# Kernel optimization log

Hardware: AMD Instinct MI355X
Metric: run time of the kernel (lower is better)

The kernel has to match this reference:

```python
"""Hybrid parallel-branch backbone for a flow-matching generator over latent tokens.

Inputs:
  x     (BATCH, SEQ, D_MODEL)      noisy latent tokens (flattened grid, row = t // GRID_W, col = t % GRID_W)
  c     (BATCH, D_MODEL)           per-sample conditioning vector (timestep + pooled condition)
  ctx   (BATCH, CTX_LEN, D_MODEL)  context tokens, an un-noised prefix passing through the same layers
  c_ctx (D_MODEL,)                 learned constant modulation vector for the context tokens
  per-layer weights stacked along a leading DEPTH axis
Output:
  (BATCH, SEQ, D_MODEL) latent stream after DEPTH layers.

Each layer: adaLN modulation -> one combined input projection -> two parallel token mixers
(A: GQA with per-head q/k RMSNorm and 2-D axial rotary, latent queries read [ctx keys ; latent keys]
in one softmax; B: multi-scale centred pooling mixer) each multiplied by its own SiLU gate path,
projected to D_MODEL, merged by per-channel sigmoid gates, one output projection, then
DeepNorm post-LayerNorm residual x <- LN(alpha * x + gate * y).
"""
import jax, jax.numpy as jnp
from jax import lax

D_MODEL = 1024
BATCH = 2
SEQ = 16384
DEPTH = 4

GRID_W = 64
CTX_LEN = 256
HEAD_DIM = 128
N_Q_HEADS = D_MODEL // HEAD_DIM
N_KV_HEADS = 2
GROUP = N_Q_HEADS // N_KV_HEADS
ATTN_WIDTH = N_Q_HEADS * HEAD_DIM
KV_WIDTH = N_KV_HEADS * HEAD_DIM
POOL_WIDTH = D_MODEL // 2
POOL_WINDOWS = (2, 4, 8, 16)
N_POOL_GROUPS = 4
POOL_GROUP = POOL_WIDTH // N_POOL_GROUPS
N_IN = 2 * ATTN_WIDTH + 2 * KV_WIDTH + 2 * POOL_WIDTH + 2 * D_MODEL
Q_BLOCK = 128
ROPE_THETA = 10000.0
ROT_AXIS = HEAD_DIM // 2
N_FREQ = ROT_AXIS // 2
EPS = 1e-6
ALPHA = (2 * DEPTH) ** 0.25
BETA = (8 * DEPTH) ** -0.25


def rms_norm(x, g):
    xf = x.astype(jnp.float32)
    y = xf * lax.rsqrt(jnp.mean(xf * xf, axis=-1, keepdims=True) + EPS)
    return (y * g.astype(jnp.float32)).astype(x.dtype)


def layer_norm(x, g, b):
    xf = x.astype(jnp.float32)
    mu = jnp.mean(xf, axis=-1, keepdims=True)
    var = jnp.mean(jnp.square(xf - mu), axis=-1, keepdims=True)
    y = (xf - mu) * lax.rsqrt(var + EPS)
    return (y * g.astype(jnp.float32) + b.astype(jnp.float32)).astype(x.dtype)


def rope_tables(L):
    t = jnp.arange(L, dtype=jnp.int32)
    row = (t // GRID_W).astype(jnp.float32)
    col = (t % GRID_W).astype(jnp.float32)
    inv_freq = 1.0 / (ROPE_THETA ** (jnp.arange(N_FREQ, dtype=jnp.float32) / N_FREQ))
    ang = jnp.stack([row[:, None] * inv_freq[None, :], col[:, None] * inv_freq[None, :]], axis=1)
    return jnp.cos(ang), jnp.sin(ang)


def apply_rope(x, cos, sin):
    xf = x.astype(jnp.float32).reshape(x.shape[:-1] + (2, 2, N_FREQ))
    x1 = xf[..., 0, :]
    x2 = xf[..., 1, :]
    out = jnp.stack([x1 * cos - x2 * sin, x1 * sin + x2 * cos], axis=-2)
    return out.reshape(x.shape).astype(x.dtype)


def split_in(h):
    sizes = (ATTN_WIDTH, KV_WIDTH, KV_WIDTH, ATTN_WIDTH, POOL_WIDTH, POOL_WIDTH, D_MODEL, D_MODEL)
    outs = []
    o = 0
    for s in sizes:
        outs.append(h[..., o:o + s])
        o += s
    return outs


def heads(q, k, v, q_g, k_g):
    B, L = q.shape[0], q.shape[1]
    q = rms_norm(q.reshape(B, L, N_KV_HEADS, GROUP, HEAD_DIM), q_g).transpose(0, 2, 3, 1, 4)
    k = rms_norm(k.reshape(B, L, N_KV_HEADS, HEAD_DIM), k_g).transpose(0, 2, 1, 3)
    v = v.reshape(B, L, N_KV_HEADS, HEAD_DIM).transpose(0, 2, 1, 3)
    return q, k, v


def attend(q, k, v):
    s = jnp.einsum('bgrqd,bgkd->bgrqk', q * (HEAD_DIM ** -0.5), k).astype(jnp.float32)
    p = jax.nn.softmax(s, axis=-1).astype(v.dtype)
    return jnp.einsum('bgrqk,bgkd->bgrqd', p, v)


def latent_attention(q, k_all, v_all):
    B, G, R, L, hd = q.shape
    nb = L // Q_BLOCK
    qb = q.reshape(B, G, R, nb, Q_BLOCK, hd).transpose(3, 0, 1, 2, 4, 5)
    ob = lax.map(lambda qblk: attend(qblk, k_all, v_all), qb)
    return ob.transpose(1, 0, 4, 2, 3, 5).reshape(B, L, G * R * hd)


def context_attention(q, k, v):
    B, G, R, T, hd = q.shape
    return attend(q, k, v).transpose(0, 3, 1, 2, 4).reshape(B, T, G * R * hd)


def window_mean(x, w):
    B, L, C = x.shape
    a = w // 2
    b = w - a
    xf = x.astype(jnp.float32)
    xp = jnp.pad(xf, ((0, 0), (a, b), (0, 0)))
    cs = jnp.concatenate([jnp.zeros((B, 1, C), jnp.float32), jnp.cumsum(xp, axis=1)], axis=1)
    s = cs[:, w:w + L] - cs[:, :L]
    t = jnp.arange(L, dtype=jnp.int32)
    cnt = (jnp.minimum(t + b, L) - jnp.maximum(t - a, 0)).astype(jnp.float32)
    return (s / cnt[None, :, None]).astype(x.dtype)


def pool_mixer(xb, w_pool, pool_scale):
    B, L, _ = xb.shape
    parts = []
    for gi, w in enumerate(POOL_WINDOWS):
        xg = xb[..., gi * POOL_GROUP:(gi + 1) * POOL_GROUP]
        parts.append(window_mean(xg, w) - xg)
    m = jnp.stack(parts, axis=2)
    y = jnp.einsum('blgc,gcd->blgd', m, w_pool).reshape(B, L, POOL_WIDTH)
    return y * pool_scale


def merge(o_attn, z_attn, p_pool, z_pool, g_attn, g_pool, w_br_a, w_br_b, w_out):
    ya = (o_attn * jax.nn.silu(z_attn)) @ w_br_a
    yb = (p_pool * jax.nn.silu(z_pool)) @ w_br_b
    y = jax.nn.sigmoid(g_attn) * ya + jax.nn.sigmoid(g_pool) * yb
    return y @ w_out


def layer(x, cx, c, c_ctx, cos, sin, w_mod, b_mod, w_in, q_g, k_g, w_pool, pool_scale,
          w_br_a, w_br_b, w_out, ln_g, ln_b, update_ctx):
    mod = jax.nn.silu(c) @ w_mod + b_mod
    mod_c = jax.nn.silu(c_ctx) @ w_mod + b_mod
    shift, scale, gate = mod[:, None, :D_MODEL], mod[:, None, D_MODEL:2 * D_MODEL], mod[:, None, 2 * D_MODEL:]
    shift_c, scale_c, gate_c = mod_c[:D_MODEL], mod_c[D_MODEL:2 * D_MODEL], mod_c[2 * D_MODEL:]
    u = x * (1.0 + scale) + shift
    uc = cx * (1.0 + scale_c) + shift_c

    q, k, v, za, xb, zb, ga, gb = split_in(u @ w_in)
    qc_, kc_, vc_, zac, xbc, zbc, gac, gbc = split_in(uc @ w_in)

    q, k, v = heads(q, k, v, q_g, k_g)
    q = apply_rope(q, cos, sin)
    k = apply_rope(k, cos, sin)
    qc, kc, vc = heads(qc_, kc_, vc_, q_g, k_g)

    k_all = jnp.concatenate([kc, k], axis=2)
    v_all = jnp.concatenate([vc, v], axis=2)
    o_lat = latent_attention(q, k_all, v_all)
    p_lat = pool_mixer(xb, w_pool, pool_scale)
    y_lat = merge(o_lat, za, p_lat, zb, ga, gb, w_br_a, w_br_b, w_out)
    x_new = layer_norm(ALPHA * x + gate * y_lat, ln_g, ln_b)

    if update_ctx:
        o_ctx = context_attention(qc, kc, vc)
        p_ctx = pool_mixer(xbc, w_pool, pool_scale)
        y_ctx = merge(o_ctx, zac, p_ctx, zbc, gac, gbc, w_br_a, w_br_b, w_out)
        cx = layer_norm(ALPHA * cx + gate_c * y_ctx, ln_g, ln_b)
    return x_new, cx


def setup_inputs(seed: int = 0) -> dict:
    key = jax.random.key(seed)
    ks = jax.random.split(key, 18)
    f32 = jnp.float32
    n = lambda k, s: jax.random.normal(k, s, f32)
    w_in = n(ks[6], (DEPTH, D_MODEL, N_IN)) * D_MODEL ** -0.5
    v_lo = ATTN_WIDTH + KV_WIDTH
    w_in = w_in.at[:, :, v_lo:v_lo + KV_WIDTH].multiply(BETA)
    return {
        "x": n(ks[0], (BATCH, SEQ, D_MODEL)),
        "c": n(ks[1], (BATCH, D_MODEL)),
        "ctx": n(ks[2], (BATCH, CTX_LEN, D_MODEL)),
        "c_ctx": n(ks[3], (D_MODEL,)),
        "w_mod": n(ks[4], (DEPTH, D_MODEL, 3 * D_MODEL)) * 0.5 * D_MODEL ** -0.5,
        "b_mod": n(ks[5], (DEPTH, 3 * D_MODEL)) * 0.01,
        "w_in": w_in,
        "q_norm": 1.0 + 0.02 * n(ks[7], (DEPTH, HEAD_DIM)),
        "k_norm": 1.0 + 0.02 * n(ks[8], (DEPTH, HEAD_DIM)),
        "w_pool": n(ks[9], (DEPTH, N_POOL_GROUPS, POOL_GROUP, POOL_GROUP)) * POOL_GROUP ** -0.5,
        "pool_scale": 1.0 + 0.1 * n(ks[10], (DEPTH, POOL_WIDTH)),
        "w_br_a": n(ks[11], (DEPTH, ATTN_WIDTH, D_MODEL)) * BETA * ATTN_WIDTH ** -0.5,
        "w_br_b": n(ks[12], (DEPTH, POOL_WIDTH, D_MODEL)) * BETA * POOL_WIDTH ** -0.5,
        "w_out": n(ks[13], (DEPTH, D_MODEL, D_MODEL)) * BETA * D_MODEL ** -0.5,
        "ln_g": 1.0 + 0.02 * n(ks[14], (DEPTH, D_MODEL)),
        "ln_b": 0.02 * n(ks[15], (DEPTH, D_MODEL)),
    }


def reference(x, c, ctx, c_ctx, w_mod, b_mod, w_in, q_norm, k_norm, w_pool, pool_scale,
              w_br_a, w_br_b, w_out, ln_g, ln_b):
    L = x.shape[1]
    cos, sin = rope_tables(L)
    cos = cos.astype(x.dtype)
    sin = sin.astype(x.dtype)
    cx = ctx
    for l in range(DEPTH):
        x, cx = layer(x, cx, c, c_ctx, cos, sin, w_mod[l], b_mod[l], w_in[l], q_norm[l], k_norm[l],
                      w_pool[l], pool_scale[l], w_br_a[l], w_br_b[l], w_out[l], ln_g[l], ln_b[l],
                      update_ctx=(l < DEPTH - 1))
    return x
```

## Files before the change

kernel.hip:

```cpp
#include <hip/hip_runtime.h>
#include <hip/hip_bf16.h>
#include <hip/hip_cooperative_groups.h>
#include <cstdio>
#include <cstdint>
namespace cg = cooperative_groups;

constexpr int DM = 1024, NBATCH = 2, SEQ = 16384, CTXL = 256, DEPTH = 4, HD = 128;
constexpr int TB = SEQ + CTXL;
constexpr int TROWS = NBATCH * TB;
constexpr int NIN = 5632;
constexpr float EPSV = 1e-6f;
constexpr float ALPHA_RES = 1.681792830507429f;
constexpr int NWAVES = 8, NTHREADS = 512;

constexpr size_t SZ_WIN = (size_t)NIN * DM * 2, SZ_WA = (size_t)DM * DM * 2, SZ_WB = (size_t)DM * 512 * 2, SZ_WO = SZ_WA, SZ_WP = (size_t)4 * 128 * 128 * 2;
constexpr size_t WS_WIN = 0;
constexpr size_t WS_WA = WS_WIN + DEPTH * SZ_WIN;
constexpr size_t WS_WB = WS_WA + DEPTH * SZ_WA;
constexpr size_t WS_WO = WS_WB + DEPTH * SZ_WB;
constexpr size_t WS_WP = WS_WO + DEPTH * SZ_WO;
constexpr size_t WS_MOD = WS_WP + DEPTH * SZ_WP;
constexpr size_t WS_ROPE = WS_MOD + (size_t)DEPTH * 3 * 3072 * 4;
constexpr size_t WS_CX = WS_ROPE + 2 * 256 * 32 * 4;
constexpr size_t WS_U = WS_CX + (size_t)512 * DM * 4;
// ... 246 lines not shown
            PG8_BAR; PG8_WAIT_L(0); PG8_MMA(0, 1, At, B1); PG8_BAR;
            PG8_LDA(At, 0, 1); PG8_STAGE(PG8_SA(0, 0), a2, voffA);
            PG8_BAR; PG8_WAIT_L(0); PG8_MMA(1, 0, At, B0); PG8_BAR; PG8_SCHED;
            PG8_STAGE(PG8_SB(0, 1), b2 + hstep, voffB);
            PG8_WAIT_V(6); PG8_BAR; PG8_MMA(1, 1, At, B1); PG8_BAR;
            PG8_LDB(B0, 1, 0); PG8_SCHED; PG8_LDA(At, 1, 0); PG8_STAGE(PG8_SA(0, 1), a2 + hstep, voffA);
            PG8_WAIT_L(8); PG8_BAR; PG8_WAIT_L(0); PG8_MMA(0, 0, At, B0); PG8_BAR; PG8_SCHED;
            PG8_LDB(B1, 1, 1); PG8_STAGE(PG8_SB(1, 0), b3, voffB);
            PG8_BAR; PG8_WAIT_L(0); PG8_MMA(0, 1, At, B1); PG8_BAR;
            PG8_LDA(At, 1, 1); PG8_STAGE(PG8_SA(1, 0), a3, voffA);
            PG8_BAR; PG8_WAIT_L(0); PG8_MMA(1, 0, At, B0); PG8_BAR; PG8_SCHED;
            PG8_STAGE(PG8_SB(1, 1), b3 + hstep, voffB);
            PG8_WAIT_V(6); PG8_BAR; PG8_MMA(1, 1, At, B1); PG8_BAR;
            }
        }
        if constexpr (ALIGN_EPI) { if (wr == 0) PG8_BAR; }
        if constexpr (!Epi::AFTER_DRAIN) { int l2 = __builtin_amdgcn_mbcnt_hi(~0u, __builtin_amdgcn_mbcnt_lo(~0u, 0u)); asm volatile("" : "+v"(l2));
            E(acc, cur, wr, wc, l2 & 15, l2 >> 4); S.done(cur); }
        if (!has_next) break;
#pragma unroll
        for (int a = 0; a < 2; ++a)
#pragma unroll
            for (int b = 0; b < 2; ++b)
#pragma unroll
                for (int m = 0; m < 4; ++m)
#pragma unroll
                    for (int n = 0; n < 2; ++n) acc[a][b][m][n] = (f32x4){0.f, 0.f, 0.f, 0.f};
        cur = nxt; cA = nA; cB = nB; ++ui;
        if constexpr (ALIGN_EPI) { if (wr == 1) PG8_BAR; }
    }
    PG8_WAIT_V(0);
    if constexpr (!ALIGN_EPI) { if (wr == 0) PG8_BAR; }
    PG8_BAR;
    if constexpr (Epi::AFTER_DRAIN) { E.fused(acc, cur, wr, wc, fr, fq, lds, wid, lane); S.done(cur); }
#undef PG8_SA
#undef PG8_SB
#undef PG8_STAGE
#undef PG8_LDA
#undef PG8_LDB
#undef PG8_MMA
#undef PG8_WAIT_V
#undef PG8_WAIT_L
#undef PG8_BAR
#undef PG8_SCHED
}
}
namespace att {
using bf16 = __hip_bfloat16;
constexpr int   D = 128, NW = 8, QBLK = 32, KVBLK = 64;
constexpr float SCALE = 0.088388347648318440f;
constexpr float THR = 8.f;
constexpr int SDEPTH = 1;
constexpr int LDQ = 1024, LDK = 256, LDO = 1024;
constexpr size_t SHM_V = KVBLK * D * 2, SHM_K = KVBLK * D * 2, SHM_ATTN = 2 * SHM_V + 2 * SHM_K + NW * 64 * 4;
using bf16x8 = __attribute__((ext_vector_type(8))) short;
using s16x4  = __attribute__((ext_vector_type(4))) short;
using f32x16 = __attribute__((ext_vector_type(16))) float;
using f32x8  = __attribute__((ext_vector_type(8))) float;
using u32x4  = __attribute__((ext_vector_type(4))) unsigned;
#define KSWZ(row, colB) ((row) * 256 + ((colB) ^ (((row) & 15) << 4)))
#define SBAR() __builtin_amdgcn_sched_barrier(0)
__device__ __forceinline__ int crow(int r, int hi) { return (r & 3) + 8 * (r >> 2) + 4 * hi; }
__device__ __forceinline__ unsigned cvtpk(float lo, float hi) { return pg8::cvt_pk_bf16(lo, hi); }
template <typename TIn> struct Stage;
template <> struct Stage<bf16>  { using T = bf16x8;
  __device__ static __forceinline__ T ld8(const bf16* p) { return *reinterpret_cast<const bf16x8*>(p); }
  __device__ static __forceinline__ bf16x8 tobf(T x) { return x; } };
template <> struct Stage<float> { using T = f32x8;
  __device__ static __forceinline__ T ld8(const float* p) { return *reinterpret_cast<const f32x8*>(p); }
  __device__ static __forceinline__ bf16x8 tobf(T x) {
    u32x4 w = {cvtpk(x[0], x[1]), cvtpk(x[2], x[3]), cvtpk(x[4], x[5]), cvtpk(x[6], x[7])}; return *reinterpret_cast<bf16x8*>(&w); } };

__device__ __forceinline__ void partialSM(f32x16& p0, f32x16& p1, float& m_reg, float& mn, float& alpha) {
  constexpr float C = SCALE * 1.4426950408889634f;
  float pmax = p0[0]; for (int r = 1; r < 16; ++r) pmax = fmaxf(pmax, p0[r]); for (int r = 0; r < 16; ++r) pmax = fmaxf(pmax, p1[r]);
  { auto rr = __builtin_amdgcn_permlane32_swap(__float_as_uint(pmax), __float_as_uint(pmax), false, false);
    pmax = fmaxf(__uint_as_float(rr[0]), __uint_as_float(rr[1])); }
  if (__builtin_expect(__all(pmax - m_reg <= THR / SCALE), 1)) { mn = m_reg; alpha = 1.f; }
  else { mn = fmaxf(m_reg, pmax); alpha = __builtin_amdgcn_exp2f((m_reg - mn) * C); m_reg = mn; }
  float mnC = -mn * C;
  for (int r = 0; r < 16; ++r) p0[r] = fmaf(p0[r], C, mnC); for (int r = 0; r < 16; ++r) p1[r] = fmaf(p1[r], C, mnC);
  for (int r = 0; r < 16; ++r) p0[r] = __builtin_amdgcn_exp2f(p0[r]);
}
__device__ __forceinline__ void finishSM(f32x16& p0, f32x16& p1, float alpha, float& l_reg, bf16x8& pa0, bf16x8& pa1, bf16x8& pa2, bf16x8& pa3) {
  for (int r = 0; r < 16; ++r) p1[r] = __builtin_amdgcn_exp2f(p1[r]);
  float ps = 0; for (int r = 0; r < 16; ++r) ps += p0[r]; for (int r = 0; r < 16; ++r) ps += p1[r];
  { auto rr = __builtin_amdgcn_permlane32_swap(__float_as_uint(ps), __float_as_uint(ps), false, false);
    ps = __uint_as_float(rr[0]) + __uint_as_float(rr[1]); }
  l_reg = l_reg * alpha + ps;
#define PK4(P, BASE, OUT) do { unsigned a0 = cvtpk(P[BASE + 0], P[BASE + 1]), a1 = cvtpk(P[BASE + 2], P[BASE + 3]);   \
    unsigned b0 = cvtpk(P[BASE + 4], P[BASE + 5]), b1 = cvtpk(P[BASE + 6], P[BASE + 7]);                              \
    auto r0 = __builtin_amdgcn_permlane32_swap(a0, b0, false, false); auto r1 = __builtin_amdgcn_permlane32_swap(a1, b1, false, false); \
    u32x4 w = {r0[0], r1[0], r0[1], r1[1]}; OUT = *reinterpret_cast<bf16x8*>(&w); } while (0)
  PK4(p0, 0, pa0); PK4(p0, 8, pa1); PK4(p1, 0, pa2); PK4(p1, 8, pa3);
#undef PK4
}
__device__ __forceinline__ void partialSM2(f32x16& p0, f32x16& p1, const float negBC) {
  constexpr float C = SCALE * 1.4426950408889634f;
  for (int r = 0; r < 16; ++r) p0[r] = fmaf(p0[r], C, negBC); for (int r = 0; r < 16; ++r) p1[r] = fmaf(p1[r], C, negBC);
  for (int r = 0; r < 16; ++r) p0[r] = __builtin_amdgcn_exp2f(p0[r]);
}
__device__ __forceinline__ void finishSM2(f32x16& p0, f32x16& p1, float& l_reg, bf16x8& pa0, bf16x8& pa1, bf16x8& pa2, bf16x8& pa3) {
  for (int r = 0; r < 16; ++r) p1[r] = __builtin_amdgcn_exp2f(p1[r]);
  float ps = 0; for (int r = 0; r < 16; ++r) ps += p0[r]; for (int r = 0; r < 16; ++r) ps += p1[r];
  l_reg += ps;
#define PK4(P, BASE, OUT) do { unsigned a0 = cvtpk(P[BASE + 0], P[BASE + 1]), a1 = cvtpk(P[BASE + 2], P[BASE + 3]);   \
    unsigned b0 = cvtpk(P[BASE + 4], P[BASE + 5]), b1 = cvtpk(P[BASE + 6], P[BASE + 7]);                              \
// ... 19 lines not shown
    p1 = __builtin_amdgcn_mfma_f32_32x32x16_bf16(b1, qr[0], cinit, 0, 0, 0); }
  for (int d0 = 1; d0 < 8; ++d0) { int cb = (d0 * 16 + hi * 8) * 2;
    bf16x8 b0 = *reinterpret_cast<const bf16x8*>((const char*)Ks + KSWZ(r32, cb));
    bf16x8 b1 = *reinterpret_cast<const bf16x8*>((const char*)Ks + KSWZ(32 + r32, cb));
    p0 = __builtin_amdgcn_mfma_f32_32x32x16_bf16(b0, qr[d0], p0, 0, 0, 0);
    p1 = __builtin_amdgcn_mfma_f32_32x32x16_bf16(b1, qr[d0], p1, 0, 0, 0); }
}
__device__ __forceinline__ int v_st(int k, int c) { const int kk = (k & ~0xC) | ((k & 4) << 1) | ((k & 8) >> 1); return ((kk >> 3) * 4 + (c >> 5)) * 512 + ((kk & 7) * 32 + (c & 31)) * 2; }
__device__ __forceinline__ int v_rd_base(int lane) { return ((lane & 3) << 3) | (((lane >> 2) & 3) << 6) | (((lane >> 4) & 1) << 5) | (((lane >> 5) & 1) << 8); }
constexpr int v_rd_off(int d0, int ks, int half) { return d0 * 512 + ks * 4096 + half * 2048; }
template <int OFF> __device__ __forceinline__ s16x4 tr_read(int vb) {
  s16x4 r; asm volatile("ds_read_b64_tr_b16 %0, %1 offset:%2" : "=&v"(r) : "v"(vb), "i"(OFF) : "memory"); return r;
}
template <int D0> __device__ __forceinline__ void pv_one(f32x16& od, int vb, bf16x8 pa0, bf16x8 pa1, bf16x8 pa2, bf16x8 pa3) {
  const s16x4 l0 = tr_read<v_rd_off(D0, 0, 0)>(vb), h0 = tr_read<v_rd_off(D0, 0, 1)>(vb), l1 = tr_read<v_rd_off(D0, 1, 0)>(vb), h1 = tr_read<v_rd_off(D0, 1, 1)>(vb);
  const s16x4 l2 = tr_read<v_rd_off(D0, 2, 0)>(vb), h2 = tr_read<v_rd_off(D0, 2, 1)>(vb), l3 = tr_read<v_rd_off(D0, 3, 0)>(vb), h3 = tr_read<v_rd_off(D0, 3, 1)>(vb);
  asm volatile("s_waitcnt lgkmcnt(0)" ::: "memory"); SBAR();
#define PK(L, H) (bf16x8){L[0], L[1], L[2], L[3], H[0], H[1], H[2], H[3]}
  od = __builtin_amdgcn_mfma_f32_32x32x16_bf16(pa0, PK(l0, h0), od, 0, 0, 0);
  od = __builtin_amdgcn_mfma_f32_32x32x16_bf16(pa1, PK(l1, h1), od, 0, 0, 0);
  od = __builtin_amdgcn_mfma_f32_32x32x16_bf16(pa2, PK(l2, h2), od, 0, 0, 0);
  od = __builtin_amdgcn_mfma_f32_32x32x16_bf16(pa3, PK(l3, h3), od, 0, 0, 0);
#undef PK
}
__device__ __forceinline__ void pv_d0(f32x16* o, int vb, bf16x8 pa0, bf16x8 pa1, bf16x8 pa2, bf16x8 pa3) {
  pv_one<0>(o[0], vb, pa0, pa1, pa2, pa3); pv_one<1>(o[1], vb, pa0, pa1, pa2, pa3); pv_one<2>(o[2], vb, pa0, pa1, pa2, pa3); pv_one<3>(o[3], vb, pa0, pa1, pa2, pa3);
}

__device__ __forceinline__ void finishSM4(f32x16& p0, f32x16& p1, float& l_reg, bf16x8& pa0, bf16x8& pa1, bf16x8& pa2, bf16x8& pa3) {
  for (int r = 0; r < 16; ++r) p1[r] = __builtin_amdgcn_exp2f(p1[r]);
  float ps = 0; for (int r = 0; r < 16; ++r) ps += p0[r]; for (int r = 0; r < 16; ++r) ps += p1[r];
  l_reg += ps;
#define PK8(P, BASE, OUT) do { u32x4 w = {cvtpk(P[BASE + 0], P[BASE + 1]), cvtpk(P[BASE + 2], P[BASE + 3]), cvtpk(P[BASE + 4], P[BASE + 5]), cvtpk(P[BASE + 6], P[BASE + 7])}; OUT = *reinterpret_cast<bf16x8*>(&w); } while (0)
  PK8(p0, 0, pa0); PK8(p0, 8, pa1); PK8(p1, 0, pa2); PK8(p1, 8, pa3);
#undef PK8
}
__device__ __forceinline__ int v_rd_base2(int lane) { return ((lane & 3) << 3) | (((lane >> 2) & 3) << 6) | (((lane >> 4) & 1) << 5) | (((lane >> 5) & 1) << 11); }
constexpr int v_rd_off2(int d0, int ks, int part) { return d0 * 512 + ks * 4096 + part * 256; }
template <int D0> __device__ __forceinline__ void pv_one2(f32x16& od, int vb, bf16x8 pa0, bf16x8 pa1, bf16x8 pa2, bf16x8 pa3) {
  const s16x4 l0 = tr_read<v_rd_off2(D0, 0, 0)>(vb), h0 = tr_read<v_rd_off2(D0, 0, 1)>(vb), l1 = tr_read<v_rd_off2(D0, 1, 0)>(vb), h1 = tr_read<v_rd_off2(D0, 1, 1)>(vb);
  const s16x4 l2 = tr_read<v_rd_off2(D0, 2, 0)>(vb), h2 = tr_read<v_rd_off2(D0, 2, 1)>(vb), l3 = tr_read<v_rd_off2(D0, 3, 0)>(vb), h3 = tr_read<v_rd_off2(D0, 3, 1)>(vb);
  asm volatile("s_waitcnt lgkmcnt(0)" ::: "memory"); SBAR();
#define PK(L, H) (bf16x8){L[0], L[1], L[2], L[3], H[0], H[1], H[2], H[3]}
  od = __builtin_amdgcn_mfma_f32_32x32x16_bf16(PK(l0, h0), pa0, od, 0, 0, 0);
  od = __builtin_amdgcn_mfma_f32_32x32x16_bf16(PK(l1, h1), pa1, od, 0, 0, 0);
  od = __builtin_amdgcn_mfma_f32_32x32x16_bf16(PK(l2, h2), pa2, od, 0, 0, 0);
  od = __builtin_amdgcn_mfma_f32_32x32x16_bf16(PK(l3, h3), pa3, od, 0, 0, 0);
#undef PK
}
__device__ __forceinline__ void pv_d02(f32x16* o, int vb, bf16x8 pa0, bf16x8 pa1, bf16x8 pa2, bf16x8 pa3) {
  pv_one2<0>(o[0], vb, pa0, pa1, pa2, pa3); pv_one2<1>(o[1], vb, pa0, pa1, pa2, pa3); pv_one2<2>(o[2], vb, pa0, pa1, pa2, pa3); pv_one2<3>(o[3], vb, pa0, pa1, pa2, pa3);
}
__device__ __forceinline__ void attn_dense_body(const bf16* Qb, const bf16* __restrict__ Kh, const bf16* __restrict__ Vh, const bf16* __restrict__ Zb,
                                                bf16* Ob, int seq, char* lds, const int wid_in, const float kmax) {
  using St = Stage<bf16>; using SQ = Stage<bf16>; using TQ = bf16;
  int lane = __builtin_amdgcn_mbcnt_hi(~0u, __builtin_amdgcn_mbcnt_lo(~0u, 0u)); asm volatile("" : "+v"(lane));
  const int wid = wid_in, tid = wid * 64 + lane, r32 = lane & 31, hi = lane >> 5;
  bf16* V_lds = (bf16*)lds; bf16* K_lds = (bf16*)(lds + 2 * SHM_V);
  float* ws = (float*)(lds + 2 * SHM_V + 2 * SHM_K) + wid * 64; float* li_l = ws; float* al_l = ws + 32;
  float l_reg = 0; f32x16 o[4] = {}; bf16x8 qr[8];
  const TQ* Qw = Qb + (long)(wid * QBLK + r32) * LDQ + hi * 8;
#pragma unroll
  for (int d0 = 0; d0 < 8; ++d0) qr[d0] = SQ::tobf(SQ::ld8(Qw + d0 * 16));
  float negBC;
  { float ss = 0.f;
#pragma unroll
    for (int d0 = 0; d0 < 8; ++d0)
#pragma unroll
      for (int e = 0; e < 8; ++e) { const float qv = __uint_as_float((unsigned)(unsigned short)qr[d0][e] << 16); ss = fmaf(qv, qv, ss); }
    auto rr = __builtin_amdgcn_permlane32_swap(__float_as_uint(ss), __float_as_uint(ss), false, false);
    ss = __uint_as_float(rr[0]) + __uint_as_float(rr[1]);
    negBC = -(sqrtf(ss) * kmax * (11.313708498984761f * 1.01f) + 0.07f); }
  f32x16 cinit; for (int r = 0; r < 16; ++r) cinit[r] = negBC;
  const int sr = tid >> 4, sc = (tid & 15) * 8, vst0 = v_st(sr, sc), vst1 = v_st(32 + sr, sc);
  const int vb0 = (int)(uintptr_t)V_lds + v_rd_base2(lane);
  struct { typename St::T vs0, vs1, ks0, ks1; } sr_[SDEPTH];
#define SLOAD(i, k0) do { sr_[i].vs0 = St::ld8(&Vh[(long)((k0) + sr) * LDK + sc]); sr_[i].vs1 = St::ld8(&Vh[(long)((k0) + 32 + sr) * LDK + sc]); \
    sr_[i].ks0 = St::ld8(&Kh[(long)((k0) + sr) * LDK + sc]); sr_[i].ks1 = St::ld8(&Kh[(long)((k0) + 32 + sr) * LDK + sc]); } while (0)
#define SWRITE(b, i) do { *(bf16x8*)((char*)V_lds + (b) * SHM_V + vst0) = St::tobf(sr_[i].vs0);          \
    *(bf16x8*)((char*)V_lds + (b) * SHM_V + vst1) = St::tobf(sr_[i].vs1); int kc = sc * 2;               \
    *(bf16x8*)((char*)K_lds + (b) * SHM_K + KSWZ(sr, kc)) = St::tobf(sr_[i].ks0);                       \
    *(bf16x8*)((char*)K_lds + (b) * SHM_K + KSWZ(32 + sr, kc)) = St::tobf(sr_[i].ks1); } while (0)
#define SWAIT() do { if constexpr (SDEPTH == 2) asm volatile("s_waitcnt vmcnt(4)" ::: "memory"); else asm volatile("s_waitcnt vmcnt(0)" ::: "memory"); } while (0)
#define RESC(a) do { if (__any((a) < 1.f)) { if (hi == 0) al_l[r32] = (a); asm volatile("s_waitcnt lgkmcnt(0)" ::: "memory"); \
    for (int d = 0; d < 4; ++d) for (int r = 0; r < 16; ++r) o[d][r] *= al_l[crow(r, hi)]; } } while (0)
  f32x16 pA0, pA1, pB0, pB1; bf16x8 pa0, pa1, pa2, pa3; const int NT = seq / KVBLK;
  constexpr int SE = 0, SO = SDEPTH - 1;
  SLOAD(SE, 0); asm volatile("s_waitcnt vmcnt(0)" ::: "memory"); SWRITE(0, SE); __syncthreads();
  qkt3(pA0, pA1, K_lds, qr, r32, hi, cinit); partialSM3(pA0);
  SLOAD(SO, KVBLK); if constexpr (SDEPTH == 2) { if (2 < NT) SLOAD(SE, 2 * KVBLK); }
  SWAIT(); SWRITE(1, SO); __syncthreads();
  for (int j = 1; j + 1 < NT; j += 2) {
    SBAR(); qkt3(pB0, pB1, (bf16*)((char*)K_lds + SHM_K), qr, r32, hi, cinit);
    finishSM4(pA0, pA1, l_reg, pa0, pa1, pa2, pa3); SBAR();
    SLOAD(SO, (j + SDEPTH) * KVBLK); SBAR();
    pv_d02(o, vb0, pa0, pa1, pa2, pa3); partialSM3(pB0);
    __syncthreads(); SWAIT(); SWRITE(0, SE);
    __syncthreads();
    SBAR(); qkt3(pA0, pA1, K_lds, qr, r32, hi, cinit);
    finishSM4(pB0, pB1, l_reg, pa0, pa1, pa2, pa3); SBAR();
    if (SDEPTH == 1 || j + 3 < NT) SLOAD(SE, (j + 1 + SDEPTH) * KVBLK); SBAR();
    pv_d02(o, vb0 + (int)SHM_V, pa0, pa1, pa2, pa3); partialSM3(pA0);
    __syncthreads(); SWAIT(); SWRITE(1, SO);
    __syncthreads();
  }
  SBAR(); qkt3(pB0, pB1, (bf16*)((char*)K_lds + SHM_K), qr, r32, hi, cinit);
  finishSM4(pA0, pA1, l_reg, pa0, pa1, pa2, pa3); SBAR();
  pv_d02(o, vb0, pa0, pa1, pa2, pa3); partialSM3(pB0);
  __syncthreads();
  finishSM4(pB0, pB1, l_reg, pa0, pa1, pa2, pa3); SBAR();
  pv_d02(o, vb0 + (int)SHM_V, pa0, pa1, pa2, pa3);
  { auto rr = __builtin_amdgcn_permlane32_swap(__float_as_uint(l_reg), __float_as_uint(l_reg), false, false); l_reg = __uint_as_float(rr[0]) + __uint_as_float(rr[1]); }
  const float rl = __builtin_amdgcn_rcpf(l_reg);
  { int lb = (wid * QBLK + r32) * LDO + 4 * hi; asm volatile("" : "+v"(lb));
    unsigned short* Ow = (unsigned short*)Ob + lb; const unsigned short* Zw = (const unsigned short*)Zb + lb;
#pragma unroll
    for (int d0 = 0; d0 < 4; ++d0)
#pragma unroll
      for (int g = 0; g < 4; ++g) { const int co = d0 * 32 + 8 * g; const unsigned long long zz = *(const unsigned long long*)(Zw + co);
        const float z0 = __uint_as_float((unsigned)(zz << 16)), z1 = __uint_as_float((unsigned)zz & 0xffff0000u), z2 = __uint_as_float((unsigned)(zz >> 32) << 16), z3 = __uint_as_float((unsigned)(zz >> 32) & 0xffff0000u);
        const unsigned w0 = cvtpk(o[d0][4 * g + 0] * rl * z0, o[d0][4 * g + 1] * rl * z1), w1 = cvtpk(o[d0][4 * g + 2] * rl * z2, o[d0][4 * g + 3] * rl * z3);
        *(unsigned long long*)(Ow + co) = (unsigned long long)w0 | ((unsigned long long)w1 << 32); } }
#undef SLOAD
#undef SWRITE
#undef SWAIT
#undef RESC
}
}

typedef unsigned short bf16_t;
typedef float f32x4 __attribute__((ext_vector_type(4)));
typedef unsigned u32x4 __attribute__((ext_vector_type(4)));
typedef unsigned u32x2v __attribute__((ext_vector_type(2)));
typedef short bf16x8v __attribute__((ext_vector_type(8)));
typedef float f32x16v __attribute__((ext_vector_type(16)));
#define LAS __attribute__((address_space(3)))
#define XB_TMO      128
#define XB_XCNT(j)  (256  + 64 * (j))
#define XB_XSUB(j)  (1280 + 64 * (j))
#define XB_XGEN(j)  (2304 + 64 * (j))
#define XB_TOP      3328
#define XB_TOPGEN   3392
#define XCD_BAR_WORDS 3456
#define XB_SPIN_CAP (1u << 18)

__device__ __forceinline__ unsigned xb_ld(unsigned* p)              { return __hip_atomic_load(p, __ATOMIC_RELAXED, __HIP_MEMORY_SCOPE_AGENT); }
__device__ __forceinline__ unsigned xb_add(unsigned* p, unsigned v) { return __hip_atomic_fetch_add(p, v, __ATOMIC_RELAXED, __HIP_MEMORY_SCOPE_AGENT); }
__device__ __forceinline__ unsigned xb_xcc_id() { return (unsigned)__builtin_amdgcn_s_getreg((3 << 11) | 20) & 0xFu; }
#define XB_SPIN(cond, bar) do { unsigned _sp = 0; while (cond) { __builtin_amdgcn_s_sleep(1); \
    if ((++_sp & 255u) == 0u) { if (xb_ld(&(bar)[XB_TMO])) break; if (_sp > XB_SPIN_CAP) { atomicAdd(&(bar)[XB_TMO], 1u); break; } } } } while (0)

struct XcdBarrier {
    unsigned* bar; unsigned x;
    volatile LAS unsigned* st;
};

__device__ __forceinline__ XcdBarrier xcd_barrier_post(unsigned* bar, volatile LAS unsigned* st, const bool leader) {
    XcdBarrier b; b.bar = bar; b.x = xb_xcc_id(); b.st = st;
    if (leader) (void)xb_add(&bar[XB_XCNT(b.x)], 1u);
    return b;
}
__device__ __forceinline__ void xcd_barrier_complete(unsigned* bar, unsigned x, unsigned& nloc, unsigned& nx) {
    const unsigned G = gridDim.x * gridDim.y * gridDim.z;
    unsigned sum, cnt, mine, sp = 0u;
    for (;;) {
        sum = 0u; cnt = 0u; mine = 0u;
#pragma unroll
        for (unsigned j = 0; j < 16; ++j) { const unsigned c = xb_ld(&bar[XB_XCNT(j)]); sum += c; cnt += (c > 0u) ? 1u : 0u; mine = (j == x) ? c : mine; }
        if (sum == G) break;
        __builtin_amdgcn_s_sleep(1);
        if ((++sp & 255u) == 0u) { if (xb_ld(&bar[XB_TMO])) break; if (sp > XB_SPIN_CAP) { atomicAdd(&bar[XB_TMO], 1u); break; } }
    }
    nloc = mine > 0u ? mine : 1u; nx = cnt > 0u ? cnt : 1u;
}

__device__ __forceinline__ void xcd_barrier(const XcdBarrier& b, const bool leader) {
    asm volatile("s_waitcnt vmcnt(0)" ::: "memory");
    __syncthreads();
    if (leader) {
// ... 143 lines not shown
            if (r < I_A) { transpose_item(pp->w_br_a + (size_t)l * DM * DM, DM, DM, (bf16_t*)(ws + WS_WA + l * SZ_WA), scr, r, lane, 0); continue; } r -= I_A;
            if (r < I_B) { transpose_item(pp->w_br_b + (size_t)l * 512 * DM, 512, DM, (bf16_t*)(ws + WS_WB + l * SZ_WB), scr, r, lane, 0); continue; } r -= I_B;
            if (r < I_O) { transpose_item(pp->w_out + (size_t)l * DM * DM, DM, DM, (bf16_t*)(ws + WS_WO + l * SZ_WO), scr, r, lane, 0); continue; } r -= I_O;
            const int g = r / I_P; r -= g * I_P;
            transpose_item(pp->w_pool + ((size_t)l * 4 + g) * 128 * 128, 128, 128, (bf16_t*)(ws + WS_WP + l * SZ_WP) + (size_t)g * 128 * 128, scr, r, lane, 0);
        }
        for (int i = bid * NTHREADS + tid; i < 256 * 32; i += G * NTHREADS) { const int pos = i >> 5, f = i & 31;
            const float invf = 1.0f / __builtin_amdgcn_exp2f(13.287712379549449f * (float)f * (1.0f / 32.0f)); const float ang = (float)pos * invf;
            double rev = (double)ang * 0.15915494309189535; rev -= floor(rev); const float fr_ = (float)rev;
            cosT[i] = __builtin_amdgcn_cosf(fr_); sinT[i] = __builtin_amdgcn_sinf(fr_); }
        __syncthreads();
        LAS float* sv = (LAS float*)l3;
        LAS float* red = sv + 3 * 1024;
        for (int i = tid; i < 3 * 1024; i += NTHREADS) { const int v = i >> 10, k = i & 1023; const float cv = v < 2 ? pp->c[v * 1024 + k] : pp->c_ctx[k]; sv[i] = cv * pg8::sigm(cv); }
        __syncthreads();
        for (int un = bid; un < DEPTH * 48; un += G) { const int l = un / 48, n = (un % 48) * 64 + lane, ks = wave;
            const float* wm = pp->w_mod + (size_t)l * DM * 3072 + (size_t)(ks * 128) * 3072 + n; float a0 = 0.f, a1 = 0.f, a2 = 0.f;
#pragma unroll 8
            for (int k = 0; k < 128; ++k) { const float w = wm[(size_t)k * 3072]; a0 += sv[ks * 128 + k] * w; a1 += sv[1024 + ks * 128 + k] * w; a2 += sv[2048 + ks * 128 + k] * w; }
            red[(ks * 3 + 0) * 64 + lane] = a0; red[(ks * 3 + 1) * 64 + lane] = a1; red[(ks * 3 + 2) * 64 + lane] = a2;
            __syncthreads();
            if (tid < 192) { const int v = tid >> 6, cl = tid & 63; float s = 0.f;
#pragma unroll
                for (int q = 0; q < 8; ++q) s += red[(q * 3 + v) * 64 + cl];
                const int nn = (un % 48) * 64 + cl; MOD[((size_t)l * 3 + v) * 3072 + nn] = s + pp->b_mod[l * 3072 + nn]; }
            __syncthreads();
        }
    } else if (sph == 1) {
    WSL(); int lane = LANE_ID(); asm volatile("" : "+v"(lane));
    for (int r = gw; r < TROWS; r += NGW) { const float* xr = xrow_c(pp->x, pp->ctx, r); const int b = r / TB, mi = (r - b * TB) < CTXL ? 2 : b;
        f32x4 v[4];
#pragma unroll
        for (int j = 0; j < 4; ++j) v[j] = *(const f32x4*)(xr + 4 * lane + 256 * j);
        store_u(v, MOD + mi * 3072, U + (size_t)r * DM, lane); }
    } else if (sph == 2) {
        {
            WSL(); pg8::Gemm g{U, (const bf16_t*)(wsl + WS_WIN + l * SZ_WIN), TROWS, NIN, DM}; pg8::StaticOrder S; S.init(TROWS, NIN, G, bid);
            pg8::EpiIn E{wsl, pp->q_norm + l * 128, pp->k_norm + l * 128, (LAS float*)(l3 + PART_OFF)};
            pg8::gemm_phase<pg8::EpiIn, pg8::StaticOrder, true, true>(l3, g, S, E, wave);
        }
    } else if (sph == 3) {
        {
            WSL(); int lane = LANE_ID(); asm volatile("" : "+v"(lane)); const bf16_t* WPt = (const bf16_t*)(wsl + WS_WP + l * SZ_WP);
            const int nunits = 1024 + (l < DEPTH - 1 ? 16 : 0);
            float kmax; { const float* kn = pp->k_norm + l * 128; kmax = fmaxf(fabsf(kn[lane]), fabsf(kn[lane + 64]));
#pragma unroll
                for (int o_ = 1; o_ < 64; o_ <<= 1) kmax = fmaxf(kmax, __shfl_xor(kmax, o_)); }
            for (int un = bid; un < nunits; un += G) {
                __syncthreads();
                int b, h, rowq, seq;
                if (un < 1024) { b = un >> 9; h = (un >> 6) & 7; rowq = b * TB + CTXL + (un & 63) * 256; seq = TB; }
                else { const int c = un - 1024; b = c >> 3; h = c & 7; rowq = b * TB; seq = CTXL; }
                const size_t qoff = (size_t)rowq * DM + h * 128, koff = (size_t)b * TB * 256 + (h >> 2) * 128;
                att::attn_dense_body((const att::bf16*)(Q + qoff), (const att::bf16*)(Kb + koff), (const att::bf16*)(Vb + koff), (const att::bf16*)(ZA + qoff), (att::bf16*)(Q + qoff), seq, (char*)lds, wave, kmax);
            }
            { unsigned* qctr = (unsigned*)(wsl + WS_BAR) + 8 + l; const int npool = (l < DEPTH - 1) ? (TROWS / 32) * 4 : (NBATCH * SEQ / 32) * 4;
              for (;;) { unsigned wq = 0u; if (lane == 0) wq = __hip_atomic_fetch_add(qctr, 1u, __ATOMIC_RELAXED, __HIP_MEMORY_SCOPE_AGENT);
                  const int wi = __builtin_amdgcn_readfirstlane((int)wq); if (wi >= npool) break;
                  int wu = wi; if (l == DEPTH - 1) { const int rc = wi >> 2, rcf = rc + (CTXL / 32) * (1 + rc / (SEQ / 32)); wu = (rcf << 2) | (wi & 3); }
                  pool_unit(XB, ZB, WPt, pp->pool_scale + l * 512, wu, lane); } }
        }
    } else if (sph == 4) {
        {
            WSL(); pg8::Gemm g{Q, (const bf16_t*)(wsl + WS_WA + l * SZ_WA), TROWS, DM, DM};
            pg8::EpiGate<0> E{wsl};
            { pg8::StaticOrder S; S.init(l == DEPTH - 1 ? NBATCH * SEQ : TROWS, DM, G, bid); S.skip = (l == DEPTH - 1); pg8::gemm_phase<pg8::EpiGate<0>, pg8::StaticOrder, true, true>(l3, g, S, E, wave); }
        }
        {
            WSL(); pg8::Gemm g{ZB, (const bf16_t*)(wsl + WS_WB + l * SZ_WB), TROWS, DM, 512};
            pg8::EpiGate<1> E{wsl};
            { pg8::StaticOrder S; S.init(l == DEPTH - 1 ? NBATCH * SEQ : TROWS, DM, G, bid); S.skip = (l == DEPTH - 1); pg8::gemm_phase<pg8::EpiGate<1>, pg8::StaticOrder, true, true>(l3, g, S, E, wave); }
        }
    } else if (sph == 5) {
        {
            WSL(); pg8::Gemm g{ZA, (const bf16_t*)(wsl + WS_WO + l * SZ_WO), TROWS, DM, DM};
            pg8::EpiRes E{MOD + (size_t)l * 3 * 3072, wsl};
            { pg8::StaticOrder S; S.init(l == DEPTH - 1 ? NBATCH * SEQ : TROWS, DM, G, bid); S.skip = (l == DEPTH - 1); pg8::gemm_phase<pg8::EpiRes, pg8::StaticOrder, true, true>(l3, g, S, E, wave); }
        }
    } else {
        {
            WSL(); int lane = LANE_ID(); asm volatile("" : "+v"(lane)); const float* modl = MOD + (size_t)l * 3 * 3072; const float* lg = pp->ln_g + l * DM; const float* lb = pp->ln_b + l * DM; const bool last = (l == DEPTH - 1);
            const float* xlat = l == 0 ? pp->x : pp->out; const float* xctx = l == 0 ? pp->ctx : CX;
            auto ln_row = [&](const int r, const f32x4 (&vin)[4]) {
                const int b = r / TB, rr = r - b * TB; const bool isctx = rr < CTXL; f32x4 v[4]; float s = 0.f;
#pragma unroll
                for (int j = 0; j < 4; ++j) { v[j] = vin[j]; s += (v[j][0] + v[j][1]) + (v[j][2] + v[j][3]); }
                const float mean = wave_sum(s) * (1.0f / DM); float s2 = 0.f;
#pragma unroll
                for (int j = 0; j < 4; ++j) { v[j] = v[j] - mean; s2 += (v[j][0] * v[j][0] + v[j][1] * v[j][1]) + (v[j][2] * v[j][2] + v[j][3] * v[j][3]); }
                const float rstd = 1.0f / sqrtf(wave_sum(s2) * (1.0f / DM) + EPSV);
                float* xo = isctx ? CX + ((size_t)b * CTXL + rr) * DM : pp->out + ((size_t)b * SEQ + (rr - CTXL)) * DM;
#pragma unroll
                for (int j = 0; j < 4; ++j) { const int c = 4 * lane + 256 * j; v[j] = v[j] * rstd * *(const f32x4*)(lg + c) + *(const f32x4*)(lb + c); *(f32x4*)(xo + c) = v[j]; }
                if (!last) store_u(v, modl + 3 * 3072 + (isctx ? 2 : b) * 3072, U + (size_t)r * DM, lane);
            };
            const int nrows = last ? NBATCH * SEQ : TROWS;
            for (int i0 = gw; i0 < nrows; i0 += 2 * NGW) {
                const int i1 = i0 + NGW; const bool has1 = i1 < nrows;
                const int r0 = last ? i0 + CTXL * (1 + i0 / SEQ) : i0, r1 = has1 ? (last ? i1 + CTXL * (1 + i1 / SEQ) : i1) : r0;
                f32x4 va[4], vb[4]; const float* xa = xrow_c(xlat, xctx, r0); const float* xb_ = xrow_c(xlat, xctx, r1);
                const bf16_t* da = DELTA + (size_t)r0 * DM; const bf16_t* db = DELTA + (size_t)r1 * DM;
#pragma unroll
                for (int j = 0; j < 4; ++j) { const int c = 4 * lane + 256 * j; const f32x4 x0 = *(const f32x4*)(xa + c), x1 = *(const f32x4*)(xb_ + c);
                    const u32x2v d0 = *(const u32x2v*)(da + c), d1 = *(const u32x2v*)(db + c);
                    va[j] = x0 * ALPHA_RES + (f32x4){pg8::bf_lo(d0.x), pg8::bf_hi(d0.x), pg8::bf_lo(d0.y), pg8::bf_hi(d0.y)};
                    vb[j] = x1 * ALPHA_RES + (f32x4){pg8::bf_lo(d1.x), pg8::bf_hi(d1.x), pg8::bf_lo(d1.y), pg8::bf_hi(d1.y)}; }
                ln_row(r0, va); if (has1) ln_row(r1, vb);
// ... 30 lines not shown
```

Before: 11.98 ms.

## Stream attention K/V tiles via direct global-to-LDS loads with triple buffering

Replaces the register-staged K/V loads (global to VGPR, then ds_write) in the attention loop with global_load_lds DMA into LDS. The buffers grow from double to triple, so the next tile's fetch is issued before compute on the current tile and the per-iteration barriers drop from two to one. The swizzled K layout and transposed V layout are now built from precomputed per-lane global offsets. This costs more LDS per block, which may lower occupancy or collide with other phases that share the LDS region.

```diff
diff --git a/kernel.hip b/kernel.hip
--- a/kernel.hip
+++ b/kernel.hip
@@ -322,7 +322,7 @@
 constexpr float THR = 8.f;
 constexpr int SDEPTH = 1;
 constexpr int LDQ = 1024, LDK = 256, LDO = 1024;
-constexpr size_t SHM_V = KVBLK * D * 2, SHM_K = KVBLK * D * 2, SHM_ATTN = 2 * SHM_V + 2 * SHM_K + NW * 64 * 4;
+constexpr size_t SHM_V = KVBLK * D * 2, SHM_K = KVBLK * D * 2, SHM_ATTN = 3 * SHM_V + 3 * SHM_K + NW * 64 * 4;
 using bf16x8 = __attribute__((ext_vector_type(8))) short;
 using s16x4  = __attribute__((ext_vector_type(4))) short;
 using f32x16 = __attribute__((ext_vector_type(16))) float;
@@ -448,12 +448,11 @@
   pv_one2<0>(o[0], vb, pa0, pa1, pa2, pa3); pv_one2<1>(o[1], vb, pa0, pa1, pa2, pa3); pv_one2<2>(o[2], vb, pa0, pa1, pa2, pa3); pv_one2<3>(o[3], vb, pa0, pa1, pa2, pa3);
 }
 __device__ __forceinline__ void attn_dense_body(const bf16* Qb, const bf16* __restrict__ Kh, const bf16* __restrict__ Vh, const bf16* __restrict__ Zb,
-                                                bf16* Ob, int seq, char* lds, const int wid_in, const float kmax) {
+                                                bf16* Ob, int seq, char* lds, const int wid_in, const float kmax, __attribute__((address_space(3))) unsigned char* lds3) {
   using St = Stage<bf16>; using SQ = Stage<bf16>; using TQ = bf16;
   int lane = __builtin_amdgcn_mbcnt_hi(~0u, __builtin_amdgcn_mbcnt_lo(~0u, 0u)); asm volatile("" : "+v"(lane));
   const int wid = wid_in, tid = wid * 64 + lane, r32 = lane & 31, hi = lane >> 5;
-  bf16* V_lds = (bf16*)lds; bf16* K_lds = (bf16*)(lds + 2 * SHM_V);
-  float* ws = (float*)(lds + 2 * SHM_V + 2 * SHM_K) + wid * 64; float* li_l = ws; float* al_l = ws + 32;
+  bf16* V_lds = (bf16*)lds; bf16* K_lds = (bf16*)(lds + 3 * SHM_V);
   float l_reg = 0; f32x16 o[4] = {}; bf16x8 qr[8];
   const TQ* Qw = Qb + (long)(wid * QBLK + r32) * LDQ + hi * 8;
 #pragma unroll
@@ -468,44 +467,49 @@
     ss = __uint_as_float(rr[0]) + __uint_as_float(rr[1]);
     negBC = -(sqrtf(ss) * kmax * (11.313708498984761f * 1.01f) + 0.07f); }
   f32x16 cinit; for (int r = 0; r < 16; ++r) cinit[r] = negBC;
-  const int sr = tid >> 4, sc = (tid & 15) * 8, vst0 = v_st(sr, sc), vst1 = v_st(32 + sr, sc);
   const int vb0 = (int)(uintptr_t)V_lds + v_rd_base2(lane);
-  struct { typename St::T vs0, vs1, ks0, ks1; } sr_[SDEPTH];
-#define SLOAD(i, k0) do { sr_[i].vs0 = St::ld8(&Vh[(long)((k0) + sr) * LDK + sc]); sr_[i].vs1 = St::ld8(&Vh[(long)((k0) + 32 + sr) * LDK + sc]); \
-    sr_[i].ks0 = St::ld8(&Kh[(long)((k0) + sr) * LDK + sc]); sr_[i].ks1 = St::ld8(&Kh[(long)((k0) + 32 + sr) * LDK + sc]); } while (0)
-#define SWRITE(b, i) do { *(bf16x8*)((char*)V_lds + (b) * SHM_V + vst0) = St::tobf(sr_[i].vs0);          \
-    *(bf16x8*)((char*)V_lds + (b) * SHM_V + vst1) = St::tobf(sr_[i].vs1); int kc = sc * 2;               \
-    *(bf16x8*)((char*)K_lds + (b) * SHM_K + KSWZ(sr, kc)) = St::tobf(sr_[i].ks0);                       \
-    *(bf16x8*)((char*)K_lds + (b) * SHM_K + KSWZ(32 + sr, kc)) = St::tobf(sr_[i].ks1); } while (0)
-#define SWAIT() do { if constexpr (SDEPTH == 2) asm volatile("s_waitcnt vmcnt(4)" ::: "memory"); else asm volatile("s_waitcnt vmcnt(0)" ::: "memory"); } while (0)
-#define RESC(a) do { if (__any((a) < 1.f)) { if (hi == 0) al_l[r32] = (a); asm volatile("s_waitcnt lgkmcnt(0)" ::: "memory"); \
-    for (int d = 0; d < 4; ++d) for (int r = 0; r < 16; ++r) o[d][r] *= al_l[crow(r, hi)]; } } while (0)
+  int koff0, koff1, voff0, voff1;
+  { const int rk0 = 8 * wid + (lane >> 4), rk1 = rk0 + 4; koff0 = rk0 * (LDK * 2) + (((lane & 15) ^ (rk0 & 15)) << 4); koff1 = rk1 * (LDK * 2) + (((lane & 15) ^ (rk1 & 15)) << 4);
+    const int st0 = 4 * wid + (lane >> 5), st1 = st0 + 2, q8 = (lane & 31) >> 2;
+    const int kk0 = ((st0 >> 2) << 3) | q8, kk1 = ((st1 >> 2) << 3) | q8;
+    const int ky0 = (kk0 & ~0xC) | ((kk0 & 4) << 1) | ((kk0 & 8) >> 1), ky1 = (kk1 & ~0xC) | ((kk1 & 4) << 1) | ((kk1 & 8) >> 1);
+    voff0 = ky0 * (LDK * 2) + ((st0 & 3) * 32 + (lane & 3) * 8) * 2; voff1 = ky1 * (LDK * 2) + ((st1 & 3) * 32 + (lane & 3) * 8) * 2; }
+#define SDMA(s, k0) do { const char* kg_ = (const char*)(Kh + (long)(k0) * LDK); const char* vg_ = (const char*)(Vh + (long)(k0) * LDK); \
+    __attribute__((address_space(3))) unsigned char* kd_ = lds3 + 3 * (int)SHM_V + (s) * (int)SHM_K + wid * 2048; __attribute__((address_space(3))) unsigned char* vd_ = lds3 + (s) * (int)SHM_V + wid * 2048; \
+    __builtin_amdgcn_global_load_lds((const unsigned*)(kg_ + koff0), (__attribute__((address_space(3))) unsigned*)kd_, 16, 0, 0); \
+    __builtin_amdgcn_global_load_lds((const unsigned*)(kg_ + koff1), (__attribute__((address_space(3))) unsigned*)(kd_ + 1024), 16, 0, 0); \
+    __builtin_amdgcn_global_load_lds((const unsigned*)(vg_ + voff0), (__attribute__((address_space(3))) unsigned*)vd_, 16, 0, 0); \
+    __builtin_amdgcn_global_load_lds((const unsigned*)(vg_ + voff1), (__attribute__((address_space(3))) unsigned*)(vd_ + 1024), 16, 0, 0); } while (0)
+#define DWAIT() asm volatile("s_waitcnt vmcnt(0)" ::: "memory")
   f32x16 pA0, pA1, pB0, pB1; bf16x8 pa0, pa1, pa2, pa3; const int NT = seq / KVBLK;
-  constexpr int SE = 0, SO = SDEPTH - 1;
-  SLOAD(SE, 0); asm volatile("s_waitcnt vmcnt(0)" ::: "memory"); SWRITE(0, SE); __syncthreads();
+  SDMA(0, 0); DWAIT(); __syncthreads();
+  SDMA(1, KVBLK);
   qkt3(pA0, pA1, K_lds, qr, r32, hi, cinit); partialSM3(pA0);
-  SLOAD(SO, KVBLK); if constexpr (SDEPTH == 2) { if (2 < NT) SLOAD(SE, 2 * KVBLK); }
-  SWAIT(); SWRITE(1, SO); __syncthreads();
+  DWAIT(); __syncthreads();
+  int sP = 0, sC = 1, sN = 2;
+#define KSLOT(s) ((bf16*)((char*)K_lds + (s) * (int)SHM_K))
+#define ROT() do { const int t_ = sP; sP = sC; sC = sN; sN = t_; } while (0)
   for (int j = 1; j + 1 < NT; j += 2) {
-    SBAR(); qkt3(pB0, pB1, (bf16*)((char*)K_lds + SHM_K), qr, r32, hi, cinit);
+    SDMA(sN, (j + 1) * KVBLK);
+    SBAR(); qkt3(pB0, pB1, KSLOT(sC), qr, r32, hi, cinit);
     finishSM4(pA0, pA1, l_reg, pa0, pa1, pa2, pa3); SBAR();
-    SLOAD(SO, (j + SDEPTH) * KVBLK); SBAR();
-    pv_d02(o, vb0, pa0, pa1, pa2, pa3); partialSM3(pB0);
-    __syncthreads(); SWAIT(); SWRITE(0, SE);
-    __syncthreads();
-    SBAR(); qkt3(pA0, pA1, K_lds, qr, r32, hi, cinit);
+    pv_d02(o, vb0 + sP * (int)SHM_V, pa0, pa1, pa2, pa3); partialSM3(pB0);
+    DWAIT(); __syncthreads(); ROT();
+    SDMA(sN, (j + 2) * KVBLK);
+    SBAR(); qkt3(pA0, pA1, KSLOT(sC), qr, r32, hi, cinit);
     finishSM4(pB0, pB1, l_reg, pa0, pa1, pa2, pa3); SBAR();
-    if (SDEPTH == 1 || j + 3 < NT) SLOAD(SE, (j + 1 + SDEPTH) * KVBLK); SBAR();
-    pv_d02(o, vb0 + (int)SHM_V, pa0, pa1, pa2, pa3); partialSM3(pA0);
-    __syncthreads(); SWAIT(); SWRITE(1, SO);
-    __syncthreads();
+    pv_d02(o, vb0 + sP * (int)SHM_V, pa0, pa1, pa2, pa3); partialSM3(pA0);
+    DWAIT(); __syncthreads(); ROT();
   }
-  SBAR(); qkt3(pB0, pB1, (bf16*)((char*)K_lds + SHM_K), qr, r32, hi, cinit);
+  SBAR(); qkt3(pB0, pB1, KSLOT(sC), qr, r32, hi, cinit);
   finishSM4(pA0, pA1, l_reg, pa0, pa1, pa2, pa3); SBAR();
-  pv_d02(o, vb0, pa0, pa1, pa2, pa3); partialSM3(pB0);
-  __syncthreads();
+  pv_d02(o, vb0 + sP * (int)SHM_V, pa0, pa1, pa2, pa3); partialSM3(pB0);
   finishSM4(pB0, pB1, l_reg, pa0, pa1, pa2, pa3); SBAR();
-  pv_d02(o, vb0 + (int)SHM_V, pa0, pa1, pa2, pa3);
+  pv_d02(o, vb0 + sC * (int)SHM_V, pa0, pa1, pa2, pa3);
+#undef KSLOT
+#undef ROT
+#undef SDMA
+#undef DWAIT
   { auto rr = __builtin_amdgcn_permlane32_swap(__float_as_uint(l_reg), __float_as_uint(l_reg), false, false); l_reg = __uint_as_float(rr[0]) + __uint_as_float(rr[1]); }
   const float rl = __builtin_amdgcn_rcpf(l_reg);
   { int lb = (wid * QBLK + r32) * LDO + 4 * hi; asm volatile("" : "+v"(lb));
@@ -517,10 +521,6 @@
         const float z0 = __uint_as_float((unsigned)(zz << 16)), z1 = __uint_as_float((unsigned)zz & 0xffff0000u), z2 = __uint_as_float((unsigned)(zz >> 32) << 16), z3 = __uint_as_float((unsigned)(zz >> 32) & 0xffff0000u);
         const unsigned w0 = cvtpk(o[d0][4 * g + 0] * rl * z0, o[d0][4 * g + 1] * rl * z1), w1 = cvtpk(o[d0][4 * g + 2] * rl * z2, o[d0][4 * g + 3] * rl * z3);
         *(unsigned long long*)(Ow + co) = (unsigned long long)w0 | ((unsigned long long)w1 << 32); } }
-#undef SLOAD
-#undef SWRITE
-#undef SWAIT
-#undef RESC
 }
 }
 
@@ -770,7 +770,7 @@
                 if (un < 1024) { b = un >> 9; h = (un >> 6) & 7; rowq = b * TB + CTXL + (un & 63) * 256; seq = TB; }
                 else { const int c = un - 1024; b = c >> 3; h = c & 7; rowq = b * TB; seq = CTXL; }
                 const size_t qoff = (size_t)rowq * DM + h * 128, koff = (size_t)b * TB * 256 + (h >> 2) * 128;
-                att::attn_dense_body((const att::bf16*)(Q + qoff), (const att::bf16*)(Kb + koff), (const att::bf16*)(Vb + koff), (const att::bf16*)(ZA + qoff), (att::bf16*)(Q + qoff), seq, (char*)lds, wave, kmax);
+                att::attn_dense_body((const att::bf16*)(Q + qoff), (const att::bf16*)(Kb + koff), (const att::bf16*)(Vb + koff), (const att::bf16*)(ZA + qoff), (att::bf16*)(Q + qoff), seq, (char*)lds, wave, kmax, l3);
             }
             { unsigned* qctr = (unsigned*)(wsl + WS_BAR) + 8 + l; const int npool = (l < DEPTH - 1) ? (TROWS / 32) * 4 : (NBATCH * SEQ / 32) * 4;
               for (;;) { unsigned wq = 0u; if (lane == 0) wq = __hip_atomic_fetch_add(qctr, 1u, __ATOMIC_RELAXED, __HIP_MEMORY_SCOPE_AGENT);
```

Result: faster. 11.61 ms (-3.1%).
